# Performance work log

Measured on AMD Instinct MI355X. Metric: run time of the kernel, lower is better.

The kernel has to match this reference:

```python
import math
import jax, jax.numpy as jnp
from jax import lax

D_MODEL = 1024
BATCH = 4
SEQ = 8192
DEPTH = 2
DEC_BATCH = 4
DEC_SEQ = 4096

EPS = 1e-6
RG_WIDTH = D_MODEL // 2
RG_BLOCKS = 8
RG_BLOCK_DIM = RG_WIDTH // RG_BLOCKS
RG_CONV_W = 4
RG_C = 8.0
DA_HEADS = 8
DA_HEAD_DIM = 64
DA_WIDTH = DA_HEADS * DA_HEAD_DIM
DILATED_PATTERNS = ((128, 1), (512, 4), (2048, 16))
DA_HALF_STEPS = 64
DA_BLOCK = 64
AB_IN_COLS = 2 * RG_WIDTH + 3 * DA_WIDTH
MLA_HEADS = 16
MLA_Q_RANK = 384
MLA_KV_RANK = 256
MLA_NOPE = 64
MLA_ROPE = 32
MLA_V = 64
MLA_QK = MLA_NOPE + MLA_ROPE
MLA_IN_COLS = MLA_Q_RANK + MLA_KV_RANK + MLA_ROPE
MLA_Q_BLOCK = 128
ROPE_THETA = 10000.0
FFN_HIDDEN = int(math.ceil(8 * D_MODEL / 3 / 256) * 256)
NEG_BIG = -1e30
N_AB = (DEPTH + 1) // 2
N_C = DEPTH // 2


def _rmsnorm(x, g):
    xf = x.astype(jnp.float32)
    y = xf * lax.rsqrt(jnp.mean(xf * xf, axis=-1, keepdims=True) + EPS)
    return (y * g.astype(jnp.float32)).astype(x.dtype)


def _swiglu(h, w_gate, w_up, w_down):
    return (jax.nn.silu(h @ w_gate) * (h @ w_up)) @ w_down


def _depthwise_conv(x, w):
    C = x.shape[-1]
    return lax.conv_general_dilated(
        x, w[:, None, :], window_strides=(1,), padding=[(2, 1)],
        dimension_numbers=("NWC", "WIO", "NWC"), feature_group_count=C)


def _lin_combine(c1, c2):
    a1, b1 = c1
    a2, b2 = c2
    return a1 * a2, a2 * b1 + b2


def _rglru_direction(x, w_a, b_a, w_i, b_i, lam, reverse):
    B, S, C = x.shape
    xb = x.reshape(B, S, RG_BLOCKS, RG_BLOCK_DIM)
    r = jax.nn.sigmoid(jnp.einsum("bshi,hij->bshj", xb, w_a).reshape(B, S, C) + b_a)
    gi = jax.nn.sigmoid(jnp.einsum("bshi,hij->bshj", xb, w_i).reshape(B, S, C) + b_i)
    log_a = -RG_C * r * jax.nn.softplus(-lam.astype(jnp.float32))
    a = jnp.exp(log_a)
    u = jnp.sqrt(-jnp.expm1(2.0 * log_a)) * (gi * x)
    _, h = lax.associative_scan(_lin_combine, (a, u), reverse=reverse, axis=1)
    return h


def _dilated_branch(q, k, v, dil, slopes):
    B, S, H, Dh = q.shape
    L = S // dil
    nb = -(-L // DA_BLOCK)
    Lp = nb * DA_BLOCK

    def to_res(t):
        return t.reshape(B, L, dil, H, Dh).transpose(0, 2, 1, 3, 4)

    qr = jnp.pad(to_res(q), ((0, 0), (0, 0), (0, Lp - L), (0, 0), (0, 0)))
    qr = qr.reshape(B, dil, nb, DA_BLOCK, H, Dh)

    def windows(t):
        tp = jnp.pad(to_res(t), ((0, 0), (0, 0), (DA_BLOCK, Lp - L + DA_BLOCK), (0, 0), (0, 0)))
        tp = tp.reshape(B, dil, nb + 2, DA_BLOCK, H, Dh)
        return jnp.concatenate([tp[:, :, :-2], tp[:, :, 1:-1], tp[:, :, 2:]], axis=3)

    kw = windows(k)
    vw = windows(v)
    s = jnp.einsum("bdnqhc,bdnkhc->bdnhqk", qr, kw,
                   preferred_element_type=jnp.float32) * (1.0 / math.sqrt(Dh))
    qi = jnp.arange(nb)[:, None] * DA_BLOCK + jnp.arange(DA_BLOCK)[None, :]
    kj = jnp.arange(nb)[:, None] * DA_BLOCK - DA_BLOCK + jnp.arange(3 * DA_BLOCK)[None, :]
    rel = kj[:, None, :] - qi[:, :, None]
    valid = (jnp.abs(rel) <= DA_HALF_STEPS) & (kj[:, None, :] >= 0) & (kj[:, None, :] < L)
    dist = (dil * jnp.abs(rel)).astype(jnp.float32)
    bias = -slopes[None, :, None, None] * dist[:, None, :, :]
    s = jnp.where(valid[:, None, :, :], s + bias, NEG_BIG)
    lse = jax.nn.logsumexp(s, axis=-1)
    p = jnp.exp(s - lse[..., None])
    o = jnp.einsum("bdnhqk,bdnkhc->bdnqhc", p, vw.astype(jnp.float32))
    o = o.reshape(B, dil, Lp, H, Dh)[:, :, :L].transpose(0, 2, 1, 3, 4).reshape(B, S, H, Dh)
    lse = lse.transpose(0, 1, 2, 4, 3).reshape(B, dil, Lp, H)[:, :, :L]
    lse = lse.transpose(0, 2, 1, 3).reshape(B, S, H)
    return o, lse


def _alibi_slopes(n):
    return jnp.asarray([2.0 ** (-8.0 * (h + 1) / n) for h in range(n)], dtype=jnp.float32)


def _mixer_ab(h, w_in, conv_w, conv_b, w_a, b_a, w_i, b_i, lam, w_out):
    B, S, _ = h.shape
    proj = h @ w_in
    xr, gate, q, k, v = jnp.split(proj, 5, axis=-1)
    xr = (_depthwise_conv(xr, conv_w) + conv_b).astype(jnp.float32)
    hr = (_rglru_direction(xr, w_a[0], b_a[0], w_i[0], b_i[0], lam[0], False)
          + _rglru_direction(xr, w_a[1], b_a[1], w_i[1], b_i[1], lam[1], True))
    y_rnn = jax.nn.gelu(gate.astype(jnp.float32)) * hr
    q = q.reshape(B, S, DA_HEADS, DA_HEAD_DIM)
    k = k.reshape(B, S, DA_HEADS, DA_HEAD_DIM)
    v = v.reshape(B, S, DA_HEADS, DA_HEAD_DIM)
    slopes = _alibi_slopes(DA_HEADS)
    outs, lses = [], []
    for _, dil in DILATED_PATTERNS:
        o_g, lse_g = _dilated_branch(q, k, v, dil, slopes)
        outs.append(o_g)
        lses.append(lse_g)
    wgt = jax.nn.softmax(jnp.stack(lses, axis=0), axis=0)
    o = jnp.sum(wgt[..., None] * jnp.stack(outs, axis=0), axis=0)
    y = jnp.concatenate([y_rnn, o.reshape(B, S, DA_WIDTH)], axis=-1).astype(h.dtype)
    return y @ w_out


def _rope_tables(S):
    inv_freq = 1.0 / (ROPE_THETA ** (jnp.arange(0, MLA_ROPE, 2, dtype=jnp.float32) / MLA_ROPE))
    ang = jnp.arange(S, dtype=jnp.float32)[:, None] * inv_freq[None, :]
    return jnp.cos(ang), jnp.sin(ang)


def _rope(t, cos, sin):
    t = t.astype(jnp.float32)
    t1, t2 = jnp.split(t, 2, axis=-1)
    c = cos[None, :, None, :]
    s = sin[None, :, None, :]
    return jnp.concatenate([t1 * c - t2 * s, t1 * s + t2 * c], axis=-1)


def _mixer_mla(h, w_in, q_norm, w_qb, kv_norm, w_kvb, w_out, cos, sin):
    B, S, _ = h.shape
    proj = h @ w_in
    cq = proj[..., :MLA_Q_RANK]
    ckv = proj[..., MLA_Q_RANK:MLA_Q_RANK + MLA_KV_RANK]
    k_rope = proj[..., MLA_Q_RANK + MLA_KV_RANK:]
    qh = (_rmsnorm(cq, q_norm) @ w_qb).reshape(B, S, MLA_HEADS, MLA_QK)
    kvh = (_rmsnorm(ckv, kv_norm) @ w_kvb).reshape(B, S, MLA_HEADS, MLA_NOPE + MLA_V)
    q = jnp.concatenate([qh[..., :MLA_NOPE].astype(jnp.float32),
                         _rope(qh[..., MLA_NOPE:], cos, sin)], axis=-1)
    kr = _rope(k_rope[:, :, None, :], cos, sin)
    k = jnp.concatenate([kvh[..., :MLA_NOPE].astype(jnp.float32),
                         jnp.broadcast_to(kr, (B, S, MLA_HEADS, MLA_ROPE))], axis=-1)
    v = kvh[..., MLA_NOPE:].astype(jnp.float32)
    scale = 1.0 / math.sqrt(MLA_QK)
    nq = S // MLA_Q_BLOCK
    qb = q.reshape(B, nq, MLA_Q_BLOCK, MLA_HEADS, MLA_QK).transpose(1, 0, 2, 3, 4)

    def attend(qblk):
        s = jnp.einsum("bqhc,bkhc->bhqk", qblk, k) * scale
        p = jax.nn.softmax(s, axis=-1)
        return jnp.einsum("bhqk,bkhc->bqhc", p, v)

    o = lax.map(attend, qb)
    o = o.transpose(1, 0, 2, 3, 4).reshape(B, S, MLA_HEADS * MLA_V).astype(h.dtype)
    return o @ w_out


def _trunk(x, norm_mix, norm_ffn, norm_final,
           ab_w_in, ab_conv_w, ab_conv_b, rg_w_a, rg_b_a, rg_w_i, rg_b_i, rg_lam, ab_w_out,
           mla_w_in, mla_q_norm, mla_w_qb, mla_kv_norm, mla_w_kvb, mla_w_out,
           ffn_w_gate, ffn_w_up, ffn_w_down):
    S = x.shape[1]
    cos, sin = _rope_tables(S)
    for layer in range(DEPTH):
        h = _rmsnorm(x, norm_mix[layer])
        j = layer // 2
        if layer % 2 == 0:
            y = _mixer_ab(h, ab_w_in[j], ab_conv_w[j], ab_conv_b[j], rg_w_a[j], rg_b_a[j],
                          rg_w_i[j], rg_b_i[j], rg_lam[j], ab_w_out[j])
        else:
            y = _mixer_mla(h, mla_w_in[j], mla_q_norm[j], mla_w_qb[j], mla_kv_norm[j],
                           mla_w_kvb[j], mla_w_out[j], cos, sin)
        x = x + y
        h = _rmsnorm(x, norm_ffn[layer])
        x = x + _swiglu(h, ffn_w_gate[layer], ffn_w_up[layer], ffn_w_down[layer])
    return _rmsnorm(x, norm_final)


def setup_inputs(seed: int = 0) -> dict:
    key = jax.random.key(seed)
    ks = jax.random.split(key, 32)
    f32 = jnp.float32

    def w(k, shape, fan_in, gain=1.0):
        return jax.random.normal(k, shape, f32) * (gain * fan_in ** -0.5)

    def gain(k, shape):
        return 1.0 + 0.02 * jax.random.normal(k, shape, f32)

    def bias(k, shape):
        return 0.02 * jax.random.normal(k, shape, f32)

    a0 = jax.random.uniform(ks[12], (N_AB, 2, RG_WIDTH), f32, 0.9, 0.999)
    return {
        "x_prompt": jax.random.normal(ks[0], (BATCH, SEQ, D_MODEL), f32),
        "x_sample": jax.random.normal(ks[1], (DEC_BATCH, DEC_SEQ, D_MODEL), f32),
        "norm_mix": gain(ks[2], (DEPTH, D_MODEL)),
        "norm_ffn": gain(ks[3], (DEPTH, D_MODEL)),
        "norm_final": gain(ks[4], (D_MODEL,)),
        "ab_w_in": w(ks[5], (N_AB, D_MODEL, AB_IN_COLS), D_MODEL),
        "ab_conv_w": w(ks[6], (N_AB, RG_CONV_W, RG_WIDTH), RG_CONV_W),
        "ab_conv_b": bias(ks[7], (N_AB, RG_WIDTH)),
        "rg_w_a": w(ks[8], (N_AB, 2, RG_BLOCKS, RG_BLOCK_DIM, RG_BLOCK_DIM), RG_BLOCK_DIM),
        "rg_b_a": bias(ks[9], (N_AB, 2, RG_WIDTH)),
        "rg_w_i": w(ks[10], (N_AB, 2, RG_BLOCKS, RG_BLOCK_DIM, RG_BLOCK_DIM), RG_BLOCK_DIM),
        "rg_b_i": bias(ks[11], (N_AB, 2, RG_WIDTH)),
        "rg_lam": jnp.log(a0) - jnp.log1p(-a0),
        "ab_w_out": w(ks[13], (N_AB, RG_WIDTH + DA_WIDTH, D_MODEL), RG_WIDTH + DA_WIDTH, 0.5),
        "mla_w_in": w(ks[14], (N_C, D_MODEL, MLA_IN_COLS), D_MODEL),
        "mla_q_norm": gain(ks[15], (N_C, MLA_Q_RANK)),
        "mla_w_qb": w(ks[16], (N_C, MLA_Q_RANK, MLA_HEADS * MLA_QK), MLA_Q_RANK),
        "mla_kv_norm": gain(ks[17], (N_C, MLA_KV_RANK)),
        "mla_w_kvb": w(ks[18], (N_C, MLA_KV_RANK, MLA_HEADS * (MLA_NOPE + MLA_V)), MLA_KV_RANK),
        "mla_w_out": w(ks[19], (N_C, MLA_HEADS * MLA_V, D_MODEL), MLA_HEADS * MLA_V, 0.5),
        "ffn_w_gate": w(ks[20], (DEPTH, D_MODEL, FFN_HIDDEN), D_MODEL),
        "ffn_w_up": w(ks[21], (DEPTH, D_MODEL, FFN_HIDDEN), D_MODEL),
        "ffn_w_down": w(ks[22], (DEPTH, FFN_HIDDEN, D_MODEL), FFN_HIDDEN, 0.5),
    }


def reference(x_prompt, x_sample, norm_mix, norm_ffn, norm_final,
              ab_w_in, ab_conv_w, ab_conv_b, rg_w_a, rg_b_a, rg_w_i, rg_b_i, rg_lam, ab_w_out,
              mla_w_in, mla_q_norm, mla_w_qb, mla_kv_norm, mla_w_kvb, mla_w_out,
              ffn_w_gate, ffn_w_up, ffn_w_down):
    params = (norm_mix, norm_ffn, norm_final,
              ab_w_in, ab_conv_w, ab_conv_b, rg_w_a, rg_b_a, rg_w_i, rg_b_i, rg_lam, ab_w_out,
              mla_w_in, mla_q_norm, mla_w_qb, mla_kv_norm, mla_w_kvb, mla_w_out,
              ffn_w_gate, ffn_w_up, ffn_w_down)
    y_prompt = _trunk(x_prompt, *params)
    y_sample = _trunk(x_sample, *params)
    return (y_prompt, y_sample)
```

## Files before the change

kernel.hip:

```cpp
#include <hip/hip_runtime.h>
#include <hip/hip_cooperative_groups.h>
#include <cstdint>
#include <cstdio>
namespace cg = cooperative_groups;

#ifndef SINGLE_LAUNCH
#define SINGLE_LAUNCH 1
#endif

typedef unsigned short u16;
typedef short bf16x8 __attribute__((ext_vector_type(8)));
typedef short s16x4 __attribute__((ext_vector_type(4)));
typedef float f32x16 __attribute__((ext_vector_type(16)));
typedef float f32x4 __attribute__((ext_vector_type(4)));
typedef float f32x2 __attribute__((ext_vector_type(2)));
typedef unsigned u32x4 __attribute__((ext_vector_type(4)));
typedef unsigned u32x2 __attribute__((ext_vector_type(2)));
typedef __bf16 bf2_t __attribute__((ext_vector_type(2)));
#define DI __device__ __forceinline__
#define VT ((int)(threadIdx.x & 255))
#define MFMA32(a, b, c) __builtin_amdgcn_mfma_f32_32x32x16_bf16((a), (b), (c), 0, 0, 0)

constexpr int M_TOT = 49152, M_P = 32768, DM = 1024, FH = 2816;
constexpr float LOG2E = 1.4426950408889634f;
constexpr size_t MiB = 1ull << 20;
constexpr size_t WT_ABIN = 0;
constexpr size_t WT_ABOUT = WT_ABIN + 2560ull * 1024 * 2;
constexpr size_t WT_GU0 = WT_ABOUT + 1024ull * 1024 * 2;
constexpr size_t WT_DOWN0 = WT_GU0 + 5632ull * 1024 * 2;
constexpr size_t WT_MLAIN = WT_DOWN0 + 1024ull * 2816 * 2;
constexpr size_t WT_QB = WT_MLAIN + 768ull * 1024 * 2;
constexpr size_t WT_KVB = WT_QB + 1536ull * 384 * 2;
constexpr size_t WT_MLAOUT = WT_KVB + 2048ull * 256 * 2;
constexpr size_t WT_GU1 = WT_MLAOUT + 1024ull * 1024 * 2;
constexpr size_t WT_DOWN1 = WT_GU1 + 5632ull * 1024 * 2;
constexpr size_t WT_GATES = WT_DOWN1 + 1024ull * 2816 * 2;
constexpr size_t WT_END = WT_GATES + 32ull * 4096 * 2;
static_assert(WT_END <= 46 * MiB, "weights region");
constexpr size_t OFF_SUM = 46 * MiB;
constexpr size_t OFF_KR = 46 * MiB;
constexpr size_t OFF_COS = 52 * MiB;
constexpr size_t OFF_SIN = 52 * MiB + 512 * 1024;
constexpr size_t OFF_H = 54 * MiB;
constexpr size_t OFF_CQN = 54 * MiB;
constexpr size_t OFF_CKVN = 90 * MiB;
constexpr size_t OFF_O = 54 * MiB;
constexpr size_t OFF_PROJ = 150 * MiB;
constexpr size_t OFF_ACT = 150 * MiB;
constexpr size_t OFF_P2 = 150 * MiB;
constexpr size_t OFF_Q = 150 * MiB;
constexpr size_t OFF_KV = 294 * MiB;
constexpr size_t OFF_Y = 390 * MiB;
constexpr size_t OFF_CARRY = 486 * MiB;
constexpr size_t OFF_BAR = 489 * MiB;
constexpr size_t WS_NEED = 490 * MiB;

struct Params {
  const float* xin0; const float* xin1;
  const float* norm_mix; const float* norm_ffn; const float* norm_final;
  const float* ab_w_in; const float* conv_w; const float* conv_b;
  const float* w_a; const float* b_a; const float* w_i; const float* b_i; const float* lam; const float* ab_w_out;
  const float* mla_w_in; const float* q_norm; const float* w_qb; const float* kv_norm; const float* w_kvb; const float* mla_w_out;
  const float* w_gate; const float* w_up; const float* w_down;
  float* out; char* ws;
};

DI float bf2f(u16 v) { return __uint_as_float(((unsigned)v) << 16); }
DI float bfs2f(short v) { return __uint_as_float(((unsigned)(u16)v) << 16); }
DI unsigned pk2(float lo, float hi) { f32x2 v = {lo, hi}; bf2_t r = __builtin_convertvector(v, bf2_t); return __builtin_bit_cast(unsigned, r); }
DI u16 f2bf(float a) { return (u16)(pk2(a, 0.f) & 0xffffu); }
DI int crow(int r, int hi) { return (r & 3) + 8 * (r >> 2) + 4 * hi; }
DI float sigmoidf_(float x) { return __builtin_amdgcn_rcpf(1.f + __builtin_amdgcn_exp2f(-1.4426950408889634f * x)); }
DI float pl32_max(float v) { auto rr = __builtin_amdgcn_permlane32_swap(__float_as_uint(v), __float_as_uint(v), false, false); return fmaxf(__uint_as_float(rr[0]), __uint_as_float(rr[1])); }
DI float pl32_sum(float v) { auto rr = __builtin_amdgcn_permlane32_swap(__float_as_uint(v), __float_as_uint(v), false, false); return __uint_as_float(rr[0]) + __uint_as_float(rr[1]); }
DI s16x4 tr_read(unsigned addr) { s16x4 r; asm volatile("ds_read_b64_tr_b16 %0, %1" : "=&v"(r) : "v"(addr) : "memory"); return r; }
template <int OFF> DI s16x4 tr_read_o(unsigned addr) { s16x4 r; asm volatile("ds_read_b64_tr_b16 %0, %1 offset:%2" : "=&v"(r) : "v"(addr), "i"(OFF) : "memory"); return r; }
DI float max_nn(float a, float b) { return __builtin_amdgcn_fmed3f(a, b, __builtin_inff()); }
#define LGKM0() do { asm volatile("s_waitcnt lgkmcnt(0)" ::: "memory"); __builtin_amdgcn_sched_barrier(0); } while (0)
DI bf16x8 cat4(s16x4 l, s16x4 h) { return (bf16x8){l[0], l[1], l[2], l[3], h[0], h[1], h[2], h[3]}; }
DI bf16x8 pack8(const f32x16& x, int s) {
  u32x4 w = {pk2(x[8 * s + 0], x[8 * s + 1]), pk2(x[8 * s + 2], x[8 * s + 3]), pk2(x[8 * s + 4], x[8 * s + 5]), pk2(x[8 * s + 6], x[8 * s + 7])};
  return __builtin_bit_cast(bf16x8, w);
}
DI void row_info(int m, int& seq_lo, int& S) { if (m < M_P) { seq_lo = m & ~8191; S = 8192; } else { seq_lo = M_P + ((m - M_P) & ~4095); S = 4096; } }

DI void tr_job(const float* __restrict__ src, int K, int N, u16* __restrict__ dst, int mode, float* tile, int bid, int nb, int& rot) {
  const int tk = K >> 6, tn = (N + 63) >> 6, nt = tk * tn;
  const int tx = VT & 63, ty = VT >> 6;
  const int t0 = (bid + nb - rot) % nb, nit = (nt + nb - 1) / nb;
  (void)tx; (void)ty;
  for (int i = 0; i < nit; ++i) {
    const int t = t0 + i * nb; const bool act = t < nt;
    const int k0 = (t / tn) << 6, n0 = (t % tn) << 6;
    __syncthreads();
    if (act) {
#pragma unroll
      for (int r = 0; r < 4; ++r) {
        const int idx = VT + 256 * r, kk = idx >> 4, c4 = idx & 15, n = n0 + c4 * 4;
        const f32x4 v = n < N ? *(const f32x4*)(src + (size_t)(k0 + kk) * N + n) : (f32x4){0.f, 0.f, 0.f, 0.f};
        float* tp = tile + kk * 65 + c4 * 4;
        tp[0] = v[0]; tp[1] = v[1]; tp[2] = v[2]; tp[3] = v[3];
      }
    }
    __syncthreads();
    if (act) {
#pragma unroll
      for (int r = 0; r < 2; ++r) {
        const int idx = VT + 256 * r, nn = idx >> 3, kc = idx & 7, n = n0 + nn;
        if (n < N) {
          const int row = mode == 0 ? n : ((n >> 5) * 64 + (n & 31) + (mode == 2 ? 32 : 0));
          const float* tp = tile + (kc * 8) * 65 + nn;
          u32x4 w = {pk2(tp[0], tp[65]), pk2(tp[2 * 65], tp[3 * 65]), pk2(tp[4 * 65], tp[5 * 65]), pk2(tp[6 * 65], tp[7 * 65])};
          *(u32x4*)(dst + (size_t)row * K + k0 + kc * 8) = w;
        }
      }
    }
  }
  rot = (rot + nt) % nb;
}

DI void rmsnorm_phase(const float* __restrict__ s0, const float* __restrict__ s1, const float* __restrict__ g, u16* outb, float* outf, int gw, int nw) {
  const int lane = threadIdx.x & 63;
  for (int m = gw; m < M_TOT; m += nw) {
    const float* src = m < M_P ? s0 + (size_t)m * DM : s1 + (size_t)(m - M_P) * DM;
    f32x4 v[4];
#pragma unroll
    for (int i = 0; i < 4; ++i) v[i] = *(const f32x4*)(src + i * 256 + lane * 4);
    float ss = 0.f;
#pragma unroll
    for (int i = 0; i < 4; ++i) ss += v[i][0] * v[i][0] + v[i][1] * v[i][1] + v[i][2] * v[i][2] + v[i][3] * v[i][3];
#pragma unroll
    for (int o = 32; o > 0; o >>= 1) ss += __shfl_xor(ss, o);
    const float rs = rsqrtf(ss * (1.f / 1024.f) + 1e-6f);
#pragma unroll
    for (int i = 0; i < 4; ++i) {
      const f32x4 gg = *(const f32x4*)(g + i * 256 + lane * 4);
      const f32x4 y = v[i] * rs * gg;
      if (outb) { u32x2 w = {pk2(y[0], y[1]), pk2(y[2], y[3])}; *(u32x2*)(outb + (size_t)m * DM + i * 256 + lane * 4) = w; }
      else *(f32x4*)(outf + (size_t)m * DM + i * 256 + lane * 4) = y;
    }
  }
}

DI void prep_phase(const Params& p, char* lds, int bid, int nb) {
  float* tile = (float*)lds;
  char* ws = p.ws;
  int rot = 0;
  tr_job(p.ab_w_in, 1024, 2560, (u16*)(ws + WT_ABIN), 0, tile, bid, nb, rot);
  tr_job(p.ab_w_out, 1024, 1024, (u16*)(ws + WT_ABOUT), 0, tile, bid, nb, rot);
  tr_job(p.w_gate, 1024, FH, (u16*)(ws + WT_GU0), 1, tile, bid, nb, rot);
  tr_job(p.w_up, 1024, FH, (u16*)(ws + WT_GU0), 2, tile, bid, nb, rot);
  tr_job(p.w_gate + (size_t)1024 * FH, 1024, FH, (u16*)(ws + WT_GU1), 1, tile, bid, nb, rot);
  tr_job(p.w_up + (size_t)1024 * FH, 1024, FH, (u16*)(ws + WT_GU1), 2, tile, bid, nb, rot);
  tr_job(p.w_down, FH, 1024, (u16*)(ws + WT_DOWN0), 0, tile, bid, nb, rot);
  tr_job(p.w_down + (size_t)FH * 1024, FH, 1024, (u16*)(ws + WT_DOWN1), 0, tile, bid, nb, rot);
  tr_job(p.mla_w_in, 1024, 672, (u16*)(ws + WT_MLAIN), 0, tile, bid, nb, rot);
  tr_job(p.w_qb, 384, 1536, (u16*)(ws + WT_QB), 0, tile, bid, nb, rot);
  tr_job(p.w_kvb, 256, 2048, (u16*)(ws + WT_KVB), 0, tile, bid, nb, rot);
  tr_job(p.mla_w_out, 1024, 1024, (u16*)(ws + WT_MLAOUT), 0, tile, bid, nb, rot);
  for (int dg = 0; dg < 32; ++dg) {
    const int cb = dg & 7, gate = (dg >> 3) & 1, dir = dg >> 4;
    const float* src = (gate == 0 ? p.w_a : p.w_i) + (size_t)(dir * 8 + cb) * 4096;
    tr_job(src, 64, 64, (u16*)(ws + WT_GATES) + (size_t)dg * 4096, 0, tile, bid, nb, rot);
  }
  const int gtid = bid * 256 + VT, gn = nb * 256;
  { u16* d = (u16*)(ws + WT_MLAIN) + (size_t)672 * 1024; for (int i = gtid; i < 96 * 1024; i += gn) d[i] = 0; }
  { float* ct = (float*)(ws + OFF_COS); float* st = (float*)(ws + OFF_SIN);
    for (int i = gtid; i < 8192 * 16; i += gn) {
      const int pos = i >> 4, k = i & 15;
      const float inv_freq = 1.0f / powf(10000.0f, (float)(2 * k) / 32.0f);
      const float ang = (float)pos * inv_freq;
      double f = (double)ang * 0.15915494309189535; f -= rint(f);
      ct[i] = __builtin_amdgcn_cosf((float)f); st[i] = __builtin_amdgcn_sinf((float)f);
    } }
  rmsnorm_phase(p.xin0, p.xin1, p.norm_mix, (u16*)(ws + OFF_H), nullptr, bid * 4 + (VT >> 6), nb * 4);
}

constexpr int GP = 72;
enum { EPI_BF16 = 0, EPI_RESID = 1, EPI_SWIGLU = 2 };
template <int EPI>
DI void gemm_phase(const u16* __restrict__ A, int lda, const u16* __restrict__ Bt, int K, int N, u16* outb, int ldo,
                   const float* r0, const float* r1, float* outf, char* lds, int bid, int nb) {
  const int tid = threadIdx.x, lane = tid & 63, wid = tid >> 6, wr = wid >> 2, wc = wid & 3, r32 = lane & 31, hi = lane >> 5;
  u16* As = (u16*)lds; u16* Bs = As + 2 * 256 * GP;
  const int nN = N >> 8, nM = M_TOT >> 8, nT = nM * nN, nk = K >> 6;
  const int lrow = tid >> 3, lch = tid & 7;
  const bool swz = (nb == 256);
  const int GN = (nN & 1) == 0 ? 2 : 1, GM = 32 / GN, nSN = nN / GN, nST = (nM / GM) * nSN;
  const int xcd = bid & 7, jb = bid >> 3;
  const int nIter = swz ? (nST - xcd + 7) / 8 : (nT - bid + nb - 1) / nb;
  for (int it = 0; it < nIter; ++it) {
    int tm, tn;
    if (swz) { const int st = xcd + 8 * it, sm = st / nSN, sn = st - sm * nSN; tm = sm * GM + jb / GN; tn = sn * GN + (jb % GN); }
    else { const int t = bid + it * nb; tm = t / nN; tn = t - tm * nN; }
    const u16* Ag = A + (size_t)(tm * 256 + lrow) * lda + lch * 8;
    const u16* Bg = Bt + (size_t)(tn * 256 + lrow) * K + lch * 8;
    f32x16 acc[4][2];
#pragma unroll
    for (int i = 0; i < 4; ++i) { acc[i][0] = f32x16{}; acc[i][1] = f32x16{}; }
    u32x4 ra0[4], rb0[4], ra1[4], rb1[4];
#define SB() __builtin_amdgcn_sched_barrier(0)
#define G_LOAD(RA, RB, KT) do { _Pragma("unroll") for (int i = 0; i < 4; ++i) { RA[i] = *(const u32x4*)(Ag + (size_t)i * 64 * lda + (KT) * 64); RB[i] = *(const u32x4*)(Bg + (size_t)i * 64 * K + (KT) * 64); } } while (0)
#define G_STORE_A(RA, BUF) do { u16* ad = As + (BUF) * 256 * GP; _Pragma("unroll") for (int i = 0; i < 4; ++i) *(u32x4*)(ad + (lrow + 64 * i) * GP + lch * 8) = RA[i]; } while (0)
#define G_STORE_B(RB, BUF) do { u16* bd = Bs + (BUF) * 256 * GP; _Pragma("unroll") for (int i = 0; i < 4; ++i) *(u32x4*)(bd + (lrow + 64 * i) * GP + lch * 8) = RB[i]; } while (0)
#define G_MMA(BUF, KS) do { const u16* as = As + (BUF) * 256 * GP + (wr * 128 + r32) * GP + hi * 8 + (KS) * 16; const u16* bs = Bs + (BUF) * 256 * GP + (wc * 64 + r32) * GP + hi * 8 + (KS) * 16; \
        const bf16x8 b0 = *(const bf16x8*)(bs), b1 = *(const bf16x8*)(bs + 32 * GP); \
        bf16x8 a_[4]; _Pragma("unroll") for (int i = 0; i < 4; ++i) a_[i] = *(const bf16x8*)(as + i * 32 * GP); \
        __builtin_amdgcn_s_setprio(1); \
        _Pragma("unroll") for (int i = 0; i < 4; ++i) { acc[i][0] = MFMA32(a_[i], b0, acc[i][0]); acc[i][1] = MFMA32(a_[i], b1, acc[i][1]); } \
        __builtin_amdgcn_s_setprio(0); } while (0)
#define G_ITER(BUF, RAC, RBC, RAN, RBN, KT) do { \
      if ((KT) + 2 < nk) G_LOAD(RAC, RBC, (KT) + 2); \
      SB(); G_MMA(BUF, 0); SB(); \
      if ((KT) + 1 < nk) G_STORE_A(RAN, (BUF) ^ 1); \
      SB(); G_MMA(BUF, 1); SB(); \
      if ((KT) + 1 < nk) G_STORE_B(RBN, (BUF) ^ 1); \
      SB(); G_MMA(BUF, 2); G_MMA(BUF, 3); SB(); \
      __syncthreads(); } while (0)
    G_LOAD(ra0, rb0, 0);
    G_LOAD(ra1, rb1, 1);
    G_STORE_A(ra0, 0); G_STORE_B(rb0, 0);
    __syncthreads();
    for (int kt = 0; kt < nk; kt += 2) {
      G_ITER(0, ra0, rb0, ra1, rb1, kt);
      G_ITER(1, ra1, rb1, ra0, rb0, kt + 1);
    }
#undef G_LOAD
#undef G_STORE_A
#undef G_STORE_B
#undef G_MMA
#undef G_ITER
    const int mrow = tm * 256 + wr * 128;
    if constexpr (EPI == EPI_BF16) {
      const int col = tn * 256 + wc * 64 + r32;
#pragma unroll
      for (int i = 0; i < 4; ++i)
#pragma unroll
        for (int reg = 0; reg < 16; ++reg) {
          u16* o0 = outb + (size_t)(mrow + i * 32 + crow(reg, hi)) * ldo + col;
          o0[0] = f2bf(acc[i][0][reg]); o0[32] = f2bf(acc[i][1][reg]);
        }
    } else if constexpr (EPI == EPI_RESID) {
      const int col = tn * 256 + wc * 64 + r32;
      const float* rb_ = (tm * 256 < M_P) ? r0 : (r1 - (size_t)M_P * DM);
#pragma unroll
      for (int i = 0; i < 4; ++i)
#pragma unroll
        for (int reg = 0; reg < 16; ++reg) {
          const size_t i0 = (size_t)(mrow + i * 32 + crow(reg, hi)) * DM + col;
          const float x0 = rb_[i0], x1 = rb_[i0 + 32];
          outf[i0] = x0 + acc[i][0][reg]; outf[i0 + 32] = x1 + acc[i][1][reg];
        }
    } else {
      const int col = (tn * 4 + wc) * 32 + r32;
#pragma unroll
      for (int i = 0; i < 4; ++i)
#pragma unroll
        for (int reg = 0; reg < 16; ++reg) {
          const float g0 = acc[i][0][reg], u0 = acc[i][1][reg];
          outb[(size_t)(mrow + i * 32 + crow(reg, hi)) * ldo + col] = f2bf(g0 * sigmoidf_(g0) * u0);
        }
    }
  }
}

template <bool FINAL>
DI void rg_phase(const Params& p, char* lds, int bid, int nb) {
  const int tid = VT, lane = tid & 63, wid = tid >> 6, r32 = lane & 31, hi = lane >> 5;
  u16* xcb = (u16*)lds;
  float* A0 = (float*)(lds + 9216);
  float* U0 = (float*)(lds + 9216 + 16384);
  float* A1 = (float*)(lds + 9216 + 32768);
  float* U1 = (float*)(lds + 9216 + 49152);
  u16* raw = (u16*)A1;
  const u16* PROJ = (const u16*)(p.ws + OFF_PROJ);
  const u16* WG = (const u16*)(p.ws + WT_GATES);
  float* SUM = (float*)(p.ws + OFF_SUM);
  const float* CARRY = (const float*)(p.ws + OFF_CARRY);
  u16* Y = (u16*)(p.ws + OFF_Y);
  const int NIT = 768 * 8, nit = (NIT + nb - 1) / nb;
  const int mt = wid >> 1, nt = wid & 1;
  int cb_loaded = -1;
  float w0 = 0.f, w1 = 0.f, w2 = 0.f, w3 = 0.f, cbias = 0.f, bav[2] = {0.f, 0.f}, biv[2] = {0.f, 0.f}, spv[2] = {0.f, 0.f};
  u32x4 rr[3], rg[2], rrn[3], rgn[2];
  auto load_item = [&](int it, u32x4 (&xr)[3], u32x4 (&xg)[2]) {
    const int gc = it >> 3, cb = it & 7, m0 = gc * 64;
    int seq_lo, S; row_info(m0, seq_lo, S); const int seq_hi = seq_lo + S;
#pragma unroll
    for (int i = 0; i < 3; ++i) {
      const int c = tid + 256 * i, row = c >> 3, ch8 = c & 7, m = m0 - 2 + row;
      xr[i] = (c < 536 && m >= seq_lo && m < seq_hi) ? *(const u32x4*)(PROJ + (size_t)m * 2560 + cb * 64 + ch8 * 8) : (u32x4){0u, 0u, 0u, 0u};
    }
    if (FINAL) {
#pragma unroll
      for (int i = 0; i < 2; ++i) { const int c = tid + 256 * i, row = c >> 3, ch8 = c & 7; xg[i] = *(const u32x4*)(PROJ + (size_t)(m0 + row) * 2560 + 512 + cb * 64 + ch8 * 8); }
    }
  };
  { const int it = bid < NIT ? bid : NIT - 1; load_item(it, rr, rg); }
  for (int k = 0; k < nit; ++k) {
    const int it0 = bid + k * nb, it = it0 < NIT ? it0 : NIT - 1;
    const int gc = it >> 3, cb = it & 7, m0 = gc * 64;
    if (cb != cb_loaded) {
      cb_loaded = cb;
      const int cc = cb * 64 + (tid & 63);
      w0 = p.conv_w[cc]; w1 = p.conv_w[512 + cc]; w2 = p.conv_w[1024 + cc]; w3 = p.conv_w[1536 + cc]; cbias = p.conv_b[cc];
      const int cg_ = cb * 64 + nt * 32 + r32;
#pragma unroll
      for (int dir = 0; dir < 2; ++dir) { bav[dir] = p.b_a[dir * 512 + cg_]; biv[dir] = p.b_i[dir * 512 + cg_]; spv[dir] = log1pf(__expf(-p.lam[dir * 512 + cg_])); }
    }
    __syncthreads();
#pragma unroll
    for (int i = 0; i < 3; ++i) { const int c = tid + 256 * i; if (c < 536) *(u32x4*)(raw + c * 8) = rr[i]; }
    { const int itn0 = bid + (k + 1) * nb, itn = itn0 < NIT ? itn0 : NIT - 1; load_item(itn, rrn, rgn); }
    __syncthreads();
    {
      const int ch = tid & 63, t0 = (tid >> 6) * 16;
      float xm2 = bf2f(raw[(t0) * 64 + ch]), xm1 = bf2f(raw[(t0 + 1) * 64 + ch]), x0 = bf2f(raw[(t0 + 2) * 64 + ch]);
#pragma unroll
      for (int t = t0; t < t0 + 16; ++t) {
        const float xp1 = bf2f(raw[(t + 3) * 64 + ch]);
        xcb[t * 72 + ch] = f2bf(w0 * xm2 + w1 * xm1 + w2 * x0 + w3 * xp1 + cbias);
        xm2 = xm1; xm1 = x0; x0 = xp1;
      }
    }
    __syncthreads();
    {
      bf16x8 af[4];
#pragma unroll
      for (int ks = 0; ks < 4; ++ks) af[ks] = *(const bf16x8*)(xcb + (mt * 32 + r32) * 72 + ks * 16 + 8 * hi);
      const int ch = nt * 32 + r32;
      float xc[16];
#pragma unroll
      for (int reg = 0; reg < 16; ++reg) xc[reg] = bf2f(xcb[(mt * 32 + crow(reg, hi)) * 72 + ch]);
#pragma unroll
      for (int dir = 0; dir < 2; ++dir) {
        f32x16 aa = {}, ai = {};
        const u16* wga = WG + (size_t)((dir * 2 + 0) * 8 + cb) * 4096 + (nt * 32 + r32) * 64 + 8 * hi;
        const u16* wgi = WG + (size_t)((dir * 2 + 1) * 8 + cb) * 4096 + (nt * 32 + r32) * 64 + 8 * hi;
#pragma unroll
        for (int ks = 0; ks < 4; ++ks) { const bf16x8 ba = *(const bf16x8*)(wga + ks * 16), bi = *(const bf16x8*)(wgi + ks * 16); aa = MFMA32(af[ks], ba, aa); ai = MFMA32(af[ks], bi, ai); }
        float* Ab = dir == 0 ? A0 : A1; float* Ub = dir == 0 ? U0 : U1;
#pragma unroll
        for (int reg = 0; reg < 16; ++reg) {
          const int tok = mt * 32 + crow(reg, hi);
          const float r = sigmoidf_(aa[reg] + bav[dir]), gi = sigmoidf_(ai[reg] + biv[dir]);
          const float la2 = -8.f * 1.4426950408889634f * r * spv[dir], a = __builtin_amdgcn_exp2f(la2);
          const float mult = __builtin_amdgcn_sqrtf(fmaxf(0.f, 1.f - a * a));
          Ab[tok * 64 + ch] = a; Ub[tok * 64 + ch] = mult * gi * xc[reg];
        }
      }
    }
    __syncthreads();
    if (wid < 2) {
      const int dir = wid, ch = lane, c = cb * 64 + ch;
      float* Ab = dir == 0 ? A0 : A1; float* Ub = dir == 0 ? U0 : U1;
      if (!FINAL) {
        float h = 0.f, P = 1.f;
#pragma unroll 16
        for (int kk = 0; kk < 64; ++kk) { const int t = dir == 0 ? kk : 63 - kk; const float a = Ab[t * 64 + ch], u = Ub[t * 64 + ch]; h = a * h + u; P *= a; }
        SUM[(size_t)((gc * 2 + dir) * 2 + 0) * 512 + c] = P; SUM[(size_t)((gc * 2 + dir) * 2 + 1) * 512 + c] = h;
      } else {
        float h = CARRY[(size_t)(gc * 2 + dir) * 512 + c];
#pragma unroll 16
        for (int kk = 0; kk < 64; ++kk) { const int t = dir == 0 ? kk : 63 - kk; const float a = Ab[t * 64 + ch], u = Ub[t * 64 + ch]; h = a * h + u; Ub[t * 64 + ch] = h; }
      }
    }
    if (FINAL) {
      __syncthreads();
#pragma unroll
      for (int i = 0; i < 2; ++i) {
        const int c = tid + 256 * i, t = c >> 3, ch8 = c & 7;
        const f32x4 ha = *(const f32x4*)(U0 + t * 64 + ch8 * 8), hb = *(const f32x4*)(U0 + t * 64 + ch8 * 8 + 4);
        const f32x4 hc = *(const f32x4*)(U1 + t * 64 + ch8 * 8), hd = *(const f32x4*)(U1 + t * 64 + ch8 * 8 + 4);
        float hs[8] = {ha[0] + hc[0], ha[1] + hc[1], ha[2] + hc[2], ha[3] + hc[3], hb[0] + hd[0], hb[1] + hd[1], hb[2] + hd[2], hb[3] + hd[3]};
        float yv[8];
#pragma unroll
        for (int j = 0; j < 8; ++j) {
          const unsigned wv = rg[i][j >> 1];
          const float gt = __uint_as_float((j & 1) ? (wv & 0xffff0000u) : (wv << 16));
          const float ge = gt * sigmoidf_(1.5957691216057308f * (gt + 0.044715f * gt * gt * gt));
          yv[j] = ge * hs[j];
        }
        u32x4 o = {pk2(yv[0], yv[1]), pk2(yv[2], yv[3]), pk2(yv[4], yv[5]), pk2(yv[6], yv[7])};
        *(u32x4*)(Y + (size_t)(m0 + t) * 1024 + cb * 64 + ch8 * 8) = o;
      }
    }
#pragma unroll
    for (int i = 0; i < 3; ++i) rr[i] = rrn[i];
#pragma unroll
    for (int i = 0; i < 2; ++i) rg[i] = rgn[i];
  }
}

DI void rg_carry_phase(const Params& p, int bid, int nb) {
  const float* __restrict__ SUM = (const float*)(p.ws + OFF_SUM);
  float* __restrict__ CARRY = (float*)(p.ws + OFF_CARRY);
  for (int idx = bid * 256 + VT; idx < 8192; idx += nb * 256) {
    const int c = idx & 511, dir = (idx >> 9) & 1, seq = idx >> 10;
    const int gc0 = seq < 4 ? seq * 128 : 512 + (seq - 4) * 64, nch = seq < 4 ? 128 : 64;
    float carry = 0.f;
    for (int k0 = 0; k0 < nch; k0 += 8) {
      float P[8], Hh[8];
#pragma unroll
      for (int j = 0; j < 8; ++j) { const int k = k0 + j, gc = dir == 0 ? gc0 + k : gc0 + nch - 1 - k; P[j] = SUM[(size_t)((gc * 2 + dir) * 2 + 0) * 512 + c]; Hh[j] = SUM[(size_t)((gc * 2 + dir) * 2 + 1) * 512 + c]; }
#pragma unroll
      for (int j = 0; j < 8; ++j) { const int k = k0 + j, gc = dir == 0 ? gc0 + k : gc0 + nch - 1 - k; CARRY[(size_t)(gc * 2 + dir) * 512 + c] = carry; carry = P[j] * carry + Hh[j]; }
    }
  }
}

DI void dil_tile_info(int ti, int m0, int& d, int& u0) {
  if (ti < 5) { d = 16; u0 = m0 - 1024 + ti * 512; } else if (ti < 13) { d = 4; u0 = m0 - 256 + (ti - 5) * 128; } else { d = 1; u0 = m0 - 64 + (ti - 13) * 32; }
}
DI void dilated_phase(const Params& p, char* lds, int gw, int nw) {
  const int lane = VT & 63, wid = VT >> 6, r32 = lane & 31, hi = lane >> 5;
  u16* Vl = (u16*)(lds + wid * 6144);
  const unsigned vbase = (unsigned)(uintptr_t)Vl;
  const int li = lane & 15, tq = li >> 2, tp = li & 3, g1 = (lane >> 4) & 1;
  const unsigned trb = vbase + (4 * hi + tq) * 192 + (16 * g1 + 4 * tp) * 2;
  const u16* PROJ = (const u16*)(p.ws + OFF_PROJ);
  u16* Y = (u16*)(p.ws + OFF_Y);
  const int vrow = lane >> 3, vch = lane & 7;
  for (int id = gw; id < 12288; id += nw) {
    const int res = id & 15, h = (id >> 4) & 7, sp = id >> 7;
    const int m0 = sp * 512 + res;
    int seq_lo, S; row_info(sp * 512, seq_lo, S); const int seq_hi = seq_lo + S;
    const int mq = m0 + 16 * r32;
    bf16x8 qf[4];
#pragma unroll
    for (int ks = 0; ks < 4; ++ks) qf[ks] = *(const bf16x8*)(PROJ + (size_t)mq * 2560 + 1024 + h * 64 + ks * 16 + 8 * hi);
    const float slope2 = exp2f(-(float)(h + 1)) * LOG2E;
    const float c1 = 0.125f * LOG2E;
    float m_run = -1e30f, l_run = 0.f; f32x16 o0 = {}, o1 = {};
    const u16* kbase = PROJ + 1536 + h * 64 + 8 * hi;
    const u16* vbaseg = PROJ + 2048 + h * 64 + vch * 8;
    bf16x8 kfA[4], kfB[4]; u32x4 vrA[4], vrB[4];
#define DIL_LOAD(KF, VR, TIV) do { int d_, u_; dil_tile_info((TIV), m0, d_, u_); \
      const int ur_ = min(max(u_ + d_ * r32, seq_lo), seq_hi - 1); \
      _Pragma("unroll") for (int ks = 0; ks < 4; ++ks) KF[ks] = *(const bf16x8*)(kbase + (size_t)ur_ * 2560 + ks * 16); \
      _Pragma("unroll") for (int i = 0; i < 4; ++i) { const int uv_ = min(max(u_ + d_ * (vrow + 8 * i), seq_lo), seq_hi - 1); VR[i] = *(const u32x4*)(vbaseg + (size_t)uv_ * 2560); } } while (0)
#define DIL_TILE(KF, VR, TIV) do { const int ti = (TIV); \
      int d, u0; dil_tile_info(ti, m0, d, u0); \
      _Pragma("unroll") \
      for (int i = 0; i < 4; ++i) *(u32x4*)(Vl + (vrow + 8 * i) * 96 + vch * 8) = VR[i]; \
      f32x16 pt = {}; \
      _Pragma("unroll") \
      for (int ks = 0; ks < 4; ++ks) pt = MFMA32(KF[ks], qf[ks], pt); \
      if (ti + 2 < 33) DIL_LOAD(KF, VR, ti + 2);     \
      const s16x4 l00 = tr_read_o<0>(trb), h00 = tr_read_o<8 * 192>(trb), l01 = tr_read_o<64>(trb), h01 = tr_read_o<8 * 192 + 64>(trb); \
      const s16x4 l10 = tr_read_o<16 * 192>(trb), h10 = tr_read_o<24 * 192>(trb), l11 = tr_read_o<16 * 192 + 64>(trb), h11 = tr_read_o<24 * 192 + 64>(trb); \
      const float fd = (float)d, lim = 64.f * fd; \
      const float fdu0 = (float)(u0 - mq + d * 4 * hi); \
      const float lo_ = fmaxf((float)(seq_lo - mq), -lim), hi_ = fminf((float)(seq_hi - 1 - mq), lim); \
      const float mid = 0.5f * (lo_ + hi_), hw = 0.5f * (hi_ - lo_); \
      const float gdu0 = fdu0 - mid; \
      float pmax = -INFINITY; \
      _Pragma("unroll") \
      for (int reg = 0; reg < 16; ++reg) { \
        const float cf = (float)((reg & 3) + 8 * (reg >> 2)); \
        const float du = fmaf(fd, cf, fdu0), g = fmaf(fd, cf, gdu0); \
        const float tv = (__builtin_fabsf(g) <= hw) ? fmaf(__builtin_fabsf(du), -slope2, pt[reg] * c1) : -INFINITY; \
        pt[reg] = tv; pmax = max_nn(pmax, tv); \
      } \
      pmax = pl32_max(pmax); \
      if (__any(pmax > m_run)) { \
        const float mn = fmaxf(m_run, pmax), alpha = __builtin_amdgcn_exp2f(m_run - mn); \
        m_run = mn; l_run *= alpha; \
      _Pragma("unroll") \
        for (int reg = 0; reg < 16; ++reg) { o0[reg] *= alpha; o1[reg] *= alpha; } \
      } \
      float ps = 0.f; \
      _Pragma("unroll") \
      for (int reg = 0; reg < 16; ++reg) { pt[reg] = __builtin_amdgcn_exp2f(pt[reg] - m_run); ps += pt[reg]; } \
      ps = pl32_sum(ps); \
      l_run += ps; \
      const bf16x8 pb0 = pack8(pt, 0), pb1 = pack8(pt, 1); \
      LGKM0(); \
      o0 = MFMA32(cat4(l00, h00), pb0, o0); o0 = MFMA32(cat4(l10, h10), pb1, o0); \
      o1 = MFMA32(cat4(l01, h01), pb0, o1); o1 = MFMA32(cat4(l11, h11), pb1, o1); \
    } while (0)
    DIL_LOAD(kfA, vrA, 0);
    DIL_LOAD(kfB, vrB, 1);
#pragma unroll 1
    for (int tp2 = 0; tp2 < 32; tp2 += 2) { DIL_TILE(kfA, vrA, tp2); DIL_TILE(kfB, vrB, tp2 + 1); }
    DIL_TILE(kfA, vrA, 32);
#undef DIL_LOAD
#undef DIL_TILE
    const float inv = 1.f / l_run;
    u16* yo = Y + (size_t)mq * 1024 + 512 + h * 64 + 4 * hi;
#pragma unroll
    for (int g = 0; g < 4; ++g) {
      u32x2 w0 = {pk2(o0[4 * g] * inv, o0[4 * g + 1] * inv), pk2(o0[4 * g + 2] * inv, o0[4 * g + 3] * inv)};
      u32x2 w1 = {pk2(o1[4 * g] * inv, o1[4 * g + 1] * inv), pk2(o1[4 * g + 2] * inv, o1[4 * g + 3] * inv)};
      *(u32x2*)(yo + 8 * g) = w0; *(u32x2*)(yo + 32 + 8 * g) = w1;
    }
  }
}

DI void mla_norm_phase(const Params& p, int gw, int nw) {
  const int lane = threadIdx.x & 63;
  const u16* P2 = (const u16*)(p.ws + OFF_P2);
  u16* CQN = (u16*)(p.ws + OFF_CQN); u16* CKVN = (u16*)(p.ws + OFF_CKVN); u16* KR = (u16*)(p.ws + OFF_KR);
  const float* ct = (const float*)(p.ws + OFF_COS); const float* st = (const float*)(p.ws + OFF_SIN);
  float gq[6], gkv[4];
#pragma unroll
  for (int i = 0; i < 6; ++i) gq[i] = p.q_norm[6 * lane + i];
#pragma unroll
  for (int i = 0; i < 4; ++i) gkv[i] = p.kv_norm[4 * lane + i];
  for (int m = gw; m < M_TOT; m += nw) {
    const u16* src = P2 + (size_t)m * 768;
    const unsigned* s32 = (const unsigned*)src;
    const unsigned w0 = s32[3 * lane], w1 = s32[3 * lane + 1], w2 = s32[3 * lane + 2];
    const u32x2 wk = *(const u32x2*)(src + 384 + 4 * lane);
    float q[6] = {__uint_as_float(w0 << 16), __uint_as_float(w0 & 0xffff0000u), __uint_as_float(w1 << 16), __uint_as_float(w1 & 0xffff0000u), __uint_as_float(w2 << 16), __uint_as_float(w2 & 0xffff0000u)};
    float kv[4] = {__uint_as_float(wk[0] << 16), __uint_as_float(wk[0] & 0xffff0000u), __uint_as_float(wk[1] << 16), __uint_as_float(wk[1] & 0xffff0000u)};
    float sq = 0.f, skv = 0.f;
#pragma unroll
    for (int i = 0; i < 6; ++i) sq += q[i] * q[i];
#pragma unroll
    for (int i = 0; i < 4; ++i) skv += kv[i] * kv[i];
#pragma unroll
    for (int o = 32; o > 0; o >>= 1) { sq += __shfl_xor(sq, o); skv += __shfl_xor(skv, o); }
    const float rq = rsqrtf(sq * (1.f / 384.f) + 1e-6f), rkv = rsqrtf(skv * (1.f / 256.f) + 1e-6f);
    unsigned* dq = (unsigned*)(CQN + (size_t)m * 384) + 3 * lane;
    dq[0] = pk2(q[0] * rq * gq[0], q[1] * rq * gq[1]); dq[1] = pk2(q[2] * rq * gq[2], q[3] * rq * gq[3]); dq[2] = pk2(q[4] * rq * gq[4], q[5] * rq * gq[5]);
    u32x2 ok = {pk2(kv[0] * rkv * gkv[0], kv[1] * rkv * gkv[1]), pk2(kv[2] * rkv * gkv[2], kv[3] * rkv * gkv[3])};
    *(u32x2*)(CKVN + (size_t)m * 256 + 4 * lane) = ok;
    if (lane < 16) {
      const int pos = m < M_P ? (m & 8191) : ((m - M_P) & 4095);
      const float t1 = bf2f(src[640 + lane]), t2 = bf2f(src[656 + lane]);
      const float c = ct[pos * 16 + lane], s = st[pos * 16 + lane];
      KR[(size_t)m * 32 + lane] = f2bf(t1 * c - t2 * s); KR[(size_t)m * 32 + 16 + lane] = f2bf(t1 * s + t2 * c);
    }
  }
}

constexpr int KP = 104, VP = 96;
DI void mla_unit(const Params& p, char* lds, int seqbase, int S, int h, int qb) {
  const int tid = threadIdx.x, lane = tid & 63, wid = tid >> 6, r32 = lane & 31, hi = lane >> 5;
  u16* Kl = (u16*)lds;
  u16* Vl = (u16*)(lds + 3 * 64 * KP * 2);
  const unsigned vbase = (unsigned)(uintptr_t)Vl;
  const int li = lane & 15, tq = li >> 2, tp = li & 3, g1 = (lane >> 4) & 1;
  const unsigned trb = vbase + (4 * hi + tq) * (VP * 2) + (16 * g1 + 4 * tp) * 2;
  const u16* Q = (const u16*)(p.ws + OFF_Q); const u16* KV = (const u16*)(p.ws + OFF_KV); const u16* KR = (const u16*)(p.ws + OFF_KR);
  u16* O = (u16*)(p.ws + OFF_O);
  const float* ct = (const float*)(p.ws + OFF_COS); const float* st = (const float*)(p.ws + OFF_SIN);
  const int pos = qb * 256 + wid * 32 + r32, qrow = seqbase + pos;
  bf16x8 qf[6];
#pragma unroll
  for (int d0 = 0; d0 < 6; ++d0) qf[d0] = *(const bf16x8*)(Q + (size_t)qrow * 1536 + h * 96 + d0 * 16 + 8 * hi);
  const float C = 0.10206207261596577f * LOG2E;
#pragma unroll
  for (int j = 0; j < 8; ++j) {
    const float c = ct[pos * 16 + 8 * hi + j], s = st[pos * 16 + 8 * hi + j];
    const float t1 = bfs2f(qf[4][j]), t2 = bfs2f(qf[5][j]);
    qf[4][j] = (short)f2bf((t1 * c - t2 * s) * C); qf[5][j] = (short)f2bf((t1 * s + t2 * c) * C);
  }
#pragma unroll
  for (int d0 = 0; d0 < 4; ++d0)
#pragma unroll
    for (int j = 0; j < 8; ++j) qf[d0][j] = (short)f2bf(bfs2f(qf[d0][j]) * C);
  const int srow = tid >> 3, sc = tid & 7, rrow = (tid >> 2) & 63, rc = tid & 3;
// ... 216 lines not shown
```

Measured before the change: 6.650 ms.

## Switch GEMM phase to 16x16x32 MFMA with XOR-swizzled unpadded LDS tiles

Rewrites the main GEMM inner loop to use 16x16x32 bf16 MFMAs over an 8x4 accumulator grid per wave, instead of 32x32x16 MFMAs over 4x2. The padded LDS row stride (72) is replaced by an unpadded 64-element stride with an XOR swizzle on the 16-byte chunk index to avoid bank conflicts. The software pipeline is simplified from a two-stage register prefetch with sched barriers to a single prefetch per k-step. The epilogues are remapped to the 16x16 output layout. The SwiGLU gate/up column interleave changes accordingly, and the looser scheduling may lose some of the previous load/compute overlap.

```diff
diff --git a/kernel.hip b/kernel.hip
--- a/kernel.hip
+++ b/kernel.hip
@@ -176,15 +176,18 @@
   rmsnorm_phase(p.xin0, p.xin1, p.norm_mix, (u16*)(ws + OFF_H), nullptr, bid * 4 + (VT >> 6), nb * 4);
 }
 
-constexpr int GP = 72;
 enum { EPI_BF16 = 0, EPI_RESID = 1, EPI_SWIGLU = 2 };
+#define MFMA16(a, b, c) __builtin_amdgcn_mfma_f32_16x16x32_bf16((a), (b), (c), 0, 0, 0)
 template <int EPI>
 DI void gemm_phase(const u16* __restrict__ A, int lda, const u16* __restrict__ Bt, int K, int N, u16* outb, int ldo,
                    const float* r0, const float* r1, float* outf, char* lds, int bid, int nb) {
-  const int tid = threadIdx.x, lane = tid & 63, wid = tid >> 6, wr = wid >> 2, wc = wid & 3, r32 = lane & 31, hi = lane >> 5;
-  u16* As = (u16*)lds; u16* Bs = As + 2 * 256 * GP;
+  const int tid = threadIdx.x, lane = tid & 63, wid = tid >> 6, wr = wid >> 2, wc = wid & 3, l15 = lane & 15, quad = lane >> 4;
+  u16* As = (u16*)lds; u16* Bs = As + 2 * 256 * 64;
   const int nN = N >> 8, nM = M_TOT >> 8, nT = nM * nN, nk = K >> 6;
   const int lrow = tid >> 3, lch = tid & 7;
+  const int sto = lrow * 64 + ((lch ^ ((lrow >> 1) & 7)) * 8);
+  const int fsw = (l15 >> 1) & 7;
+  const int fo0 = ((0 * 4 + quad) ^ fsw) * 8, fo1 = ((1 * 4 + quad) ^ fsw) * 8;
   const bool swz = (nb == 256);
   const int GN = (nN & 1) == 0 ? 2 : 1, GM = 32 / GN, nSN = nN / GN, nST = (nM / GM) * nSN;
   const int xcd = bid & 7, jb = bid >> 3;
@@ -195,70 +198,65 @@
     else { const int t = bid + it * nb; tm = t / nN; tn = t - tm * nN; }
     const u16* Ag = A + (size_t)(tm * 256 + lrow) * lda + lch * 8;
     const u16* Bg = Bt + (size_t)(tn * 256 + lrow) * K + lch * 8;
-    f32x16 acc[4][2];
-#pragma unroll
-    for (int i = 0; i < 4; ++i) { acc[i][0] = f32x16{}; acc[i][1] = f32x16{}; }
-    u32x4 ra0[4], rb0[4], ra1[4], rb1[4];
-#define SB() __builtin_amdgcn_sched_barrier(0)
-#define G_LOAD(RA, RB, KT) do { _Pragma("unroll") for (int i = 0; i < 4; ++i) { RA[i] = *(const u32x4*)(Ag + (size_t)i * 64 * lda + (KT) * 64); RB[i] = *(const u32x4*)(Bg + (size_t)i * 64 * K + (KT) * 64); } } while (0)
-#define G_STORE_A(RA, BUF) do { u16* ad = As + (BUF) * 256 * GP; _Pragma("unroll") for (int i = 0; i < 4; ++i) *(u32x4*)(ad + (lrow + 64 * i) * GP + lch * 8) = RA[i]; } while (0)
-#define G_STORE_B(RB, BUF) do { u16* bd = Bs + (BUF) * 256 * GP; _Pragma("unroll") for (int i = 0; i < 4; ++i) *(u32x4*)(bd + (lrow + 64 * i) * GP + lch * 8) = RB[i]; } while (0)
-#define G_MMA(BUF, KS) do { const u16* as = As + (BUF) * 256 * GP + (wr * 128 + r32) * GP + hi * 8 + (KS) * 16; const u16* bs = Bs + (BUF) * 256 * GP + (wc * 64 + r32) * GP + hi * 8 + (KS) * 16; \
-        const bf16x8 b0 = *(const bf16x8*)(bs), b1 = *(const bf16x8*)(bs + 32 * GP); \
-        bf16x8 a_[4]; _Pragma("unroll") for (int i = 0; i < 4; ++i) a_[i] = *(const bf16x8*)(as + i * 32 * GP); \
+    f32x4 acc[8][4];
+#pragma unroll
+    for (int i = 0; i < 8; ++i)
+#pragma unroll
+      for (int j = 0; j < 4; ++j) acc[i][j] = (f32x4){0.f, 0.f, 0.f, 0.f};
+    u32x4 ra[4], rb[4];
+#define G_LOAD(KT) do { _Pragma("unroll") for (int i = 0; i < 4; ++i) { ra[i] = *(const u32x4*)(Ag + (size_t)i * 64 * lda + (KT) * 64); rb[i] = *(const u32x4*)(Bg + (size_t)i * 64 * K + (KT) * 64); } } while (0)
+#define G_STORE(BUF) do { u16* ad = As + (BUF) * 256 * 64 + sto; u16* bd = Bs + (BUF) * 256 * 64 + sto; _Pragma("unroll") for (int i = 0; i < 4; ++i) { *(u32x4*)(ad + i * 64 * 64) = ra[i]; *(u32x4*)(bd + i * 64 * 64) = rb[i]; } } while (0)
+#define G_MMA(BUF, FO) do { const u16* as = As + (BUF) * 256 * 64 + (wr * 128 + l15) * 64 + (FO); const u16* bs = Bs + (BUF) * 256 * 64 + (wc * 64 + l15) * 64 + (FO); \
+        bf16x8 b_[4], a_[8]; \
+        _Pragma("unroll") for (int j = 0; j < 4; ++j) b_[j] = *(const bf16x8*)(bs + j * 16 * 64); \
+        _Pragma("unroll") for (int i = 0; i < 8; ++i) a_[i] = *(const bf16x8*)(as + i * 16 * 64); \
         __builtin_amdgcn_s_setprio(1); \
-        _Pragma("unroll") for (int i = 0; i < 4; ++i) { acc[i][0] = MFMA32(a_[i], b0, acc[i][0]); acc[i][1] = MFMA32(a_[i], b1, acc[i][1]); } \
+        _Pragma("unroll") for (int i = 0; i < 8; ++i) { _Pragma("unroll") for (int j = 0; j < 4; ++j) acc[i][j] = MFMA16(a_[i], b_[j], acc[i][j]); } \
         __builtin_amdgcn_s_setprio(0); } while (0)
-#define G_ITER(BUF, RAC, RBC, RAN, RBN, KT) do { \
-      if ((KT) + 2 < nk) G_LOAD(RAC, RBC, (KT) + 2); \
-      SB(); G_MMA(BUF, 0); SB(); \
-      if ((KT) + 1 < nk) G_STORE_A(RAN, (BUF) ^ 1); \
-      SB(); G_MMA(BUF, 1); SB(); \
-      if ((KT) + 1 < nk) G_STORE_B(RBN, (BUF) ^ 1); \
-      SB(); G_MMA(BUF, 2); G_MMA(BUF, 3); SB(); \
-      __syncthreads(); } while (0)
-    G_LOAD(ra0, rb0, 0);
-    G_LOAD(ra1, rb1, 1);
-    G_STORE_A(ra0, 0); G_STORE_B(rb0, 0);
+    G_LOAD(0);
+    G_STORE(0);
     __syncthreads();
-    for (int kt = 0; kt < nk; kt += 2) {
-      G_ITER(0, ra0, rb0, ra1, rb1, kt);
-      G_ITER(1, ra1, rb1, ra0, rb0, kt + 1);
+    for (int kt = 0; kt < nk; ++kt) {
+      const int cur = kt & 1;
+      if (kt + 1 < nk) G_LOAD(kt + 1);
+      G_MMA(cur, fo0);
+      G_MMA(cur, fo1);
+      if (kt + 1 < nk) G_STORE(cur ^ 1);
+      __syncthreads();
     }
 #undef G_LOAD
-#undef G_STORE_A
-#undef G_STORE_B
+#undef G_STORE
 #undef G_MMA
-#undef G_ITER
-    const int mrow = tm * 256 + wr * 128;
+    const int mrow = tm * 256 + wr * 128 + quad * 4;
     if constexpr (EPI == EPI_BF16) {
-      const int col = tn * 256 + wc * 64 + r32;
-#pragma unroll
-      for (int i = 0; i < 4; ++i)
-#pragma unroll
-        for (int reg = 0; reg < 16; ++reg) {
-          u16* o0 = outb + (size_t)(mrow + i * 32 + crow(reg, hi)) * ldo + col;
-          o0[0] = f2bf(acc[i][0][reg]); o0[32] = f2bf(acc[i][1][reg]);
+      const int col = tn * 256 + wc * 64 + l15;
+#pragma unroll
+      for (int i = 0; i < 8; ++i)
+#pragma unroll
+        for (int r = 0; r < 4; ++r) {
+          u16* o0 = outb + (size_t)(mrow + i * 16 + r) * ldo + col;
+          o0[0] = f2bf(acc[i][0][r]); o0[16] = f2bf(acc[i][1][r]); o0[32] = f2bf(acc[i][2][r]); o0[48] = f2bf(acc[i][3][r]);
         }
     } else if constexpr (EPI == EPI_RESID) {
-      const int col = tn * 256 + wc * 64 + r32;
+      const int col = tn * 256 + wc * 64 + l15;
       const float* rb_ = (tm * 256 < M_P) ? r0 : (r1 - (size_t)M_P * DM);
 #pragma unroll
-      for (int i = 0; i < 4; ++i)
-#pragma unroll
-        for (int reg = 0; reg < 16; ++reg) {
-          const size_t i0 = (size_t)(mrow + i * 32 + crow(reg, hi)) * DM + col;
-          const float x0 = rb_[i0], x1 = rb_[i0 + 32];
-          outf[i0] = x0 + acc[i][0][reg]; outf[i0 + 32] = x1 + acc[i][1][reg];
+      for (int i = 0; i < 8; ++i)
+#pragma unroll
+        for (int r = 0; r < 4; ++r) {
+          const size_t i0 = (size_t)(mrow + i * 16 + r) * DM + col;
+          const float x0 = rb_[i0], x1 = rb_[i0 + 16], x2 = rb_[i0 + 32], x3 = rb_[i0 + 48];
+          outf[i0] = x0 + acc[i][0][r]; outf[i0 + 16] = x1 + acc[i][1][r]; outf[i0 + 32] = x2 + acc[i][2][r]; outf[i0 + 48] = x3 + acc[i][3][r];
         }
     } else {
-      const int col = (tn * 4 + wc) * 32 + r32;
-#pragma unroll
-      for (int i = 0; i < 4; ++i)
-#pragma unroll
-        for (int reg = 0; reg < 16; ++reg) {
-          const float g0 = acc[i][0][reg], u0 = acc[i][1][reg];
-          outb[(size_t)(mrow + i * 32 + crow(reg, hi)) * ldo + col] = f2bf(g0 * sigmoidf_(g0) * u0);
+      const int col = (tn * 4 + wc) * 32 + l15;
+#pragma unroll
+      for (int i = 0; i < 8; ++i)
+#pragma unroll
+        for (int r = 0; r < 4; ++r) {
+          const float g0 = acc[i][0][r], u0 = acc[i][2][r], g1 = acc[i][1][r], u1 = acc[i][3][r];
+          u16* o0 = outb + (size_t)(mrow + i * 16 + r) * ldo + col;
+          o0[0] = f2bf(g0 * sigmoidf_(g0) * u0); o0[16] = f2bf(g1 * sigmoidf_(g1) * u1);
         }
     }
   }
```

After: 6.391 ms. 1.04x faster.
